# Kernel optimization log

Measured on AMD Instinct MI355X. Metric: run time of the kernel, lower is better.

The kernel has to match this reference:

```python
import math
import jax, jax.numpy as jnp
from jax import lax
import numpy as np

D_MODEL = 2048
BATCH = 4
SEQ = 2048
DEPTH = 1
DEC_BATCH = 128
DEC_SEQ = 1

A_CHUNK = 128
A_GROUP_DIM = 128
A_GROUPS = D_MODEL // A_GROUP_DIM
D_A = A_GROUPS * A_GROUP_DIM
B_HEADS = 16
B_HEAD_DIM = 128
D_B = B_HEADS * B_HEAD_DIM
CONV_W = 4
DELTA_CHUNK = 64
D_FF = 4 * D_MODEL
D_IN = 2 * D_A + 4 * D_B + 2 * B_HEADS + 2 * D_MODEL
ALPHA = (2.0 * DEPTH) ** 0.25
BETA_INIT = (8.0 * DEPTH) ** -0.25
LN_EPS = 1e-5
RMS_EPS = 1e-6


def layer_norm(x, g, b):
    xf = x.astype(jnp.float32)
    mu = jnp.mean(xf, axis=-1, keepdims=True)
    var = jnp.mean(jnp.square(xf - mu), axis=-1, keepdims=True)
    return ((xf - mu) * lax.rsqrt(var + LN_EPS) * g + b).astype(x.dtype)


def l2norm(x):
    xf = x.astype(jnp.float32)
    return (xf * lax.rsqrt(jnp.sum(jnp.square(xf), axis=-1, keepdims=True) + RMS_EPS)).astype(x.dtype)


def gated_rms_norm(o, z, w):
    of = o.astype(jnp.float32)
    of = of * lax.rsqrt(jnp.mean(jnp.square(of), axis=-1, keepdims=True) + RMS_EPS)
    return (of * w * jax.nn.silu(z.astype(jnp.float32))).astype(o.dtype)


def chunk_spatial_gate(u, v, w_s, b_s):
    b, t, _ = v.shape
    pad = (-t) % A_CHUNK
    nc = (t + pad) // A_CHUNK
    vp = jnp.pad(v, ((0, 0), (0, pad), (0, 0))).reshape(b, nc, A_CHUNK, A_GROUPS, A_GROUP_DIM)
    idx = jnp.arange(A_CHUNK)
    causal = idx[:, None] >= idx[None, :]
    w = jnp.where(causal[None], w_s, 0.0)
    mixed = jnp.einsum('gts,bcsgd->bctgd', w, vp) + jnp.transpose(b_s)[None, None, :, :, None]
    mixed = mixed.reshape(b, nc * A_CHUNK, D_A)[:, :t]
    return u * mixed.astype(u.dtype)


def gated_delta_rule(q, k, v, beta, g, s0):
    b, t, h, dk = q.shape
    dv = v.shape[-1]
    out_dtype = v.dtype
    pad = (-t) % DELTA_CHUNK
    nc = (t + pad) // DELTA_CHUNK

    def blocks(a):
        a = a.astype(jnp.float32)
        a = jnp.pad(a, [(0, 0), (0, pad)] + [(0, 0)] * (a.ndim - 2))
        a = a.reshape((b, nc, DELTA_CHUNK) + a.shape[2:])
        return jnp.moveaxis(a, 3, 1)

    q, k, v, beta, g = blocks(q), blocks(k), blocks(v), blocks(beta), blocks(g)
    gc = jnp.cumsum(g, axis=-1)
    idx = jnp.arange(DELTA_CHUNK)
    incl = idx[:, None] >= idx[None, :]
    strict = idx[:, None] > idx[None, :]
    decay = jnp.exp(jnp.where(incl, gc[..., :, None] - gc[..., None, :], -jnp.inf))
    kb = k * beta[..., None]
    vb = v * beta[..., None]
    n = jnp.where(strict, jnp.einsum('bhnid,bhnjd->bhnij', kb, k) * decay, 0.0)
    eye = jnp.eye(DELTA_CHUNK, dtype=jnp.float32)
    tmat = lax.linalg.triangular_solve(eye + n, jnp.broadcast_to(eye, n.shape),
                                       left_side=True, lower=True, unit_diagonal=True)
    w_val = jnp.einsum('bhnij,bhnje->bhnie', tmat, vb)
    k_cd = jnp.einsum('bhnij,bhnjd->bhnid', tmat, kb * jnp.exp(gc)[..., None])
    attn = jnp.einsum('bhnid,bhnjd->bhnij', q, k) * decay
    q_dec = q * jnp.exp(gc)[..., None]
    k_dec = k * jnp.exp(gc[..., -1:] - gc)[..., None]
    g_last = jnp.exp(gc[..., -1])
    xs = (jnp.moveaxis(w_val, 2, 0), jnp.moveaxis(k_cd, 2, 0), jnp.moveaxis(attn, 2, 0),
          jnp.moveaxis(q_dec, 2, 0), jnp.moveaxis(k_dec, 2, 0), jnp.moveaxis(g_last, 2, 0))

    def step(s, xc):
        w_c, kcd_c, attn_c, qd_c, kd_c, gl_c = xc
        v_new = w_c - jnp.einsum('bhid,bhde->bhie', kcd_c, s)
        o_c = jnp.einsum('bhid,bhde->bhie', qd_c, s) + jnp.einsum('bhij,bhje->bhie', attn_c, v_new)
        s = s * gl_c[..., None, None] + jnp.einsum('bhid,bhie->bhde', kd_c, v_new)
        return s, o_c

    s_fin, o = lax.scan(step, s0.astype(jnp.float32), xs)
    o = jnp.transpose(o, (1, 0, 3, 2, 4)).reshape(b, nc * DELTA_CHUNK, h, dv)[:, :t]
    return o.astype(out_dtype), s_fin.astype(s0.dtype)


def hybrid_layer(x, conv_buf, s0, w_in, w_s, b_s, ln_v_g, ln_v_b, w_conv, a_log, dt_bias, w_onorm,
                 w_proj_a, w_proj_b, w_o, ln1_g, ln1_b, w_up, w_down, ln2_g, ln2_b):
    b, t, _ = x.shape
    p = jnp.einsum('btd,de->bte', x, w_in)
    sizes = [D_A, D_A, 3 * D_B, D_B, B_HEADS, B_HEADS, D_MODEL, D_MODEL]
    points = [int(s) for s in np.cumsum(sizes)[:-1]]
    u, va, qkv, z, beta_logit, a_logit, gate_a, gate_b = jnp.split(p, points, axis=-1)
    u = jax.nn.gelu(u, approximate=False)
    va = layer_norm(jax.nn.gelu(va, approximate=False), ln_v_g, ln_v_b)
    y_a = chunk_spatial_gate(u, va, w_s, b_s)
    xp = jnp.concatenate([conv_buf.astype(qkv.dtype), qkv], axis=1)
    new_conv = xp[:, t:]
    acc = xp[:, 0:t] * w_conv[0]
    for j in range(1, CONV_W):
        acc = acc + xp[:, j:j + t] * w_conv[j]
    qkv_c = jax.nn.silu(acc)
    q, k, vb = jnp.split(qkv_c, 3, axis=-1)
    q = l2norm(q.reshape(b, t, B_HEADS, B_HEAD_DIM)) * (B_HEAD_DIM ** -0.5)
    k = l2norm(k.reshape(b, t, B_HEADS, B_HEAD_DIM))
    vb = vb.reshape(b, t, B_HEADS, B_HEAD_DIM)
    beta = jax.nn.sigmoid(beta_logit.astype(jnp.float32))
    g = -jnp.exp(a_log.astype(jnp.float32)) * jax.nn.softplus(a_logit.astype(jnp.float32) + dt_bias.astype(jnp.float32))
    o, s_new = gated_delta_rule(q, k, vb, beta, g, s0)
    y_b = gated_rms_norm(o, z.reshape(b, t, B_HEADS, B_HEAD_DIM), w_onorm).reshape(b, t, D_B)
    m = jax.nn.sigmoid(gate_a) * (y_a @ w_proj_a) + jax.nn.sigmoid(gate_b) * (y_b @ w_proj_b)
    x1 = layer_norm(ALPHA * x + m @ w_o, ln1_g, ln1_b)
    h = jnp.square(jax.nn.relu(x1 @ w_up)) @ w_down
    y = layer_norm(ALPHA * x1 + h, ln2_g, ln2_b)
    return y, va, new_conv, s_new


def setup_inputs(seed: int = 0) -> dict:
    key = jax.random.key(seed)
    ks = jax.random.split(key, 24)

    def nrm(k, shape, scale):
        return jax.random.normal(k, shape, jnp.float32) * scale

    x_prompt = nrm(ks[0], (BATCH, SEQ, D_MODEL), 1.0)
    x_sample = nrm(ks[1], (DEC_BATCH, DEC_SEQ, D_MODEL), 1.0)
    state_conv = nrm(ks[2], (DEPTH, DEC_BATCH, CONV_W - 1, 3 * D_B), 1.0)
    state_ssm = nrm(ks[3], (DEPTH, DEC_BATCH, B_HEADS, B_HEAD_DIM, B_HEAD_DIM), 0.1)
    w_in = nrm(ks[4], (DEPTH, D_MODEL, D_IN), D_MODEL ** -0.5)
    w_s = nrm(ks[5], (DEPTH, A_GROUPS, A_CHUNK, A_CHUNK), A_CHUNK ** -0.5)
    b_s = 1.0 + nrm(ks[6], (DEPTH, A_GROUPS, A_CHUNK), 0.01)
    ln_v_g = 1.0 + nrm(ks[7], (DEPTH, D_A), 0.02)
    ln_v_b = nrm(ks[8], (DEPTH, D_A), 0.02)
    w_conv = nrm(ks[9], (DEPTH, CONV_W, 3 * D_B), CONV_W ** -0.5)
    a_log = jnp.log(jax.random.uniform(ks[10], (DEPTH, B_HEADS), jnp.float32, minval=1.0, maxval=16.0))
    dt = jnp.exp(jax.random.uniform(ks[11], (DEPTH, B_HEADS), jnp.float32,
                                    minval=math.log(1e-3), maxval=math.log(1e-1)))
    dt_bias = dt + jnp.log(-jnp.expm1(-dt))
    w_onorm = 1.0 + nrm(ks[12], (DEPTH, B_HEAD_DIM), 0.02)
    w_proj_a = nrm(ks[13], (DEPTH, D_A, D_MODEL), D_A ** -0.5)
    w_proj_b = nrm(ks[14], (DEPTH, D_B, D_MODEL), D_B ** -0.5)
    w_o = nrm(ks[15], (DEPTH, D_MODEL, D_MODEL), BETA_INIT * D_MODEL ** -0.5)
    ln1_g = 1.0 + nrm(ks[16], (DEPTH, D_MODEL), 0.02)
    ln1_b = nrm(ks[17], (DEPTH, D_MODEL), 0.02)
    w_up = nrm(ks[18], (DEPTH, D_MODEL, D_FF), D_MODEL ** -0.5)
    w_down = nrm(ks[19], (DEPTH, D_FF, D_MODEL), BETA_INIT * D_FF ** -0.5)
    ln2_g = 1.0 + nrm(ks[20], (DEPTH, D_MODEL), 0.02)
    ln2_b = nrm(ks[21], (DEPTH, D_MODEL), 0.02)
    return {"x_prompt": x_prompt, "x_sample": x_sample, "state_conv": state_conv, "state_ssm": state_ssm,
            "w_in": w_in, "w_s": w_s, "b_s": b_s, "ln_v_g": ln_v_g, "ln_v_b": ln_v_b, "w_conv": w_conv,
            "a_log": a_log, "dt_bias": dt_bias, "w_onorm": w_onorm, "w_proj_a": w_proj_a,
            "w_proj_b": w_proj_b, "w_o": w_o, "ln1_g": ln1_g, "ln1_b": ln1_b, "w_up": w_up,
            "w_down": w_down, "ln2_g": ln2_g, "ln2_b": ln2_b}


def reference(x_prompt, x_sample, state_conv, state_ssm, w_in, w_s, b_s, ln_v_g, ln_v_b, w_conv, a_log,
              dt_bias, w_onorm, w_proj_a, w_proj_b, w_o, ln1_g, ln1_b, w_up, w_down, ln2_g, ln2_b):
    yp = x_prompt
    ys = x_sample
    bp = x_prompt.shape[0]
    conv_p, ssm_p, vrows_s, conv_s, ssm_s = [], [], [], [], []
    for l in range(DEPTH):
        lw = (w_in[l], w_s[l], b_s[l], ln_v_g[l], ln_v_b[l], w_conv[l], a_log[l], dt_bias[l], w_onorm[l],
              w_proj_a[l], w_proj_b[l], w_o[l], ln1_g[l], ln1_b[l], w_up[l], w_down[l], ln2_g[l], ln2_b[l])
        conv0 = jnp.zeros((bp, CONV_W - 1, 3 * D_B), x_prompt.dtype)
        ssm0 = jnp.zeros((bp, B_HEADS, B_HEAD_DIM, B_HEAD_DIM), x_prompt.dtype)
        yp, _, cp, sp = hybrid_layer(yp, conv0, ssm0, *lw)
        ys, vs, cs, ss = hybrid_layer(ys, state_conv[l], state_ssm[l], *lw)
        conv_p.append(cp)
        ssm_p.append(sp)
        vrows_s.append(vs)
        conv_s.append(cs)
        ssm_s.append(ss)
    new_conv_prompt = jnp.stack(conv_p)
    new_ssm_prompt = jnp.stack(ssm_p)
    new_gmlp_v_sample = jnp.stack(vrows_s)
    new_conv_sample = jnp.stack(conv_s)
    new_ssm_sample = jnp.stack(ssm_s)
    return (yp, ys, new_conv_prompt, new_ssm_prompt, new_gmlp_v_sample, new_conv_sample, new_ssm_sample)
```

## Files before the change

### kernel.hip

```cpp
#include <hip/hip_runtime.h>
#include <hip/hip_cooperative_groups.h>
#include <cstdio>
#include <cstdint>
namespace cg = cooperative_groups;

#define LAS __attribute__((address_space(3)))
typedef unsigned short bf16_t;
typedef short bf16x8 __attribute__((ext_vector_type(8)));
typedef short s16x4 __attribute__((ext_vector_type(4)));
typedef float f32x2 __attribute__((ext_vector_type(2)));
typedef float f32x4 __attribute__((ext_vector_type(4)));
typedef float f32x16 __attribute__((ext_vector_type(16)));
typedef unsigned u32x2 __attribute__((ext_vector_type(2)));
typedef unsigned u32x4 __attribute__((ext_vector_type(4)));

constexpr int DM = 2048, SEQ = 2048, NBP = 4, MP = 8192, MS = 128, MT = 8320, MPAD = 8448;
constexpr int N1 = 16640, DFF = 8192, DQKV = 6144;
constexpr float ALPHA = 1.189207115002721f, LN_EPS = 1e-5f, RMS_EPS = 1e-6f;
constexpr int LDS_BYTES = 160768;
constexpr size_t MiB = 1u << 20;
constexpr size_t WS_BG = 1 * MiB, WS_VSTAT = 3 * MiB, WS_GL = 6 * MiB;
constexpr size_t WS_WPT = 8 * MiB, WS_WOT = 24 * MiB, WS_U = 32 * MiB, WS_Z = 65 * MiB, WS_VA = 98 * MiB, WS_QKV = 131 * MiB;
constexpr size_t WS_GA = 230 * MiB, WS_GB = 263 * MiB, WS_W1T = 296 * MiB, WS_XB = 361 * MiB, WS_PS = 296 * MiB;
constexpr size_t WS_MTMP = 296 * MiB, WS_MB = 362 * MiB, WS_R1 = 395 * MiB, WS_H = 296 * MiB;
constexpr size_t WS_WUPT = 32 * MiB, WS_WDNT = 64 * MiB, WS_X1 = 131 * MiB, WS_X1B = 197 * MiB, WS_R2 = 230 * MiB;
constexpr size_t WS_PART = 472 * MiB;
constexpr size_t WS_END = 504 * MiB;
constexpr int PS_ITEM = 90112;
constexpr int PS_W = 0, PS_KCD = 32768, PS_QD = 49152, PS_KDT = 65536, PS_AT = 81920;
constexpr size_t O_YP = 0, O_YS = 16777216, O_CP = 17039360, O_SP = 17113088, O_GV = 18161664, O_CS = 18423808, O_SS = 20783104;

__device__ __forceinline__ unsigned pk2(float lo, float hi) { typedef __bf16 b2 __attribute__((ext_vector_type(2))); f32x2 v = {lo, hi}; b2 b = __builtin_convertvector(v, b2); return __builtin_bit_cast(unsigned, b); }
__device__ __forceinline__ float bf2f(unsigned short b) { return __uint_as_float((unsigned)b << 16); }
__device__ __forceinline__ float bflo(unsigned w) { return __uint_as_float(w << 16); }
__device__ __forceinline__ float bfhi(unsigned w) { return __uint_as_float(w & 0xffff0000u); }
__device__ __forceinline__ float sigmoidf_(float x) { return 1.0f / (1.0f + __expf(-x)); }
__device__ __forceinline__ float siluf_(float x) { return x / (1.0f + __expf(-x)); }
__device__ __forceinline__ float wave_sum(float v) {
#pragma unroll
    for (int o = 1; o < 64; o <<= 1) v += __shfl_xor(v, o);
    return v;
}
__device__ __forceinline__ void lds_barrier() { asm volatile("s_waitcnt lgkmcnt(0)\n\ts_barrier" ::: "memory"); }
__device__ __forceinline__ f32x2 gelu_pk(f32x2 v) {
    const f32x2 av = __builtin_elementwise_abs(v), d = av * 0.2316418882f + 1.0f;
    f32x2 t; t.x = __builtin_amdgcn_rcpf(d.x); t.y = __builtin_amdgcn_rcpf(d.y);
    f32x2 q = t * 0.5307027145f + (-0.7265760135f); q = q * t + 0.7107068705f; q = q * t + (-0.142248368f); q = q * t + 0.127414796f; q = q * t;
    const f32x2 s = (v * v) * (-0.72134752044f);
    f32x2 e; e.x = __builtin_amdgcn_exp2f(s.x); e.y = __builtin_amdgcn_exp2f(s.y);
    const f32x2 m = v * (q * e), r = v - m;
    f32x2 o; o.x = v.x < 0.f ? m.x : r.x; o.y = v.y < 0.f ? m.y : r.y; return o;
}
__device__ __forceinline__ f32x4 gelu4(f32x4 v) { f32x2 a = gelu_pk((f32x2){v[0], v[1]}), b = gelu_pk((f32x2){v[2], v[3]}); return (f32x4){a.x, a.y, b.x, b.y}; }

namespace pg8 {
constexpr int BM = 256, BK = 64, HALF = 128, HTB = HALF * BK * 2, STAGE_BYTES = 8 * HTB, NXCD = 8, WGM = 8;
__host__ __device__ __forceinline__ int lds_byte(int r, int c) { const int st = (r >> 4) * 2 + (c >> 5), rr = r & 15, cc = c & 31, ob = rr * 64 + cc * 2; return st * 1024 + (ob ^ (((ob >> 9) & 1) << 5)); }
__host__ __device__ __forceinline__ void stage_rc(int b, int& R, int& C) { const int st = b / 1024, sb = b % 1024, swz = sb ^ (((sb >> 9) & 1) << 5); R = (st >> 1) * 16 + swz / 64; C = (st & 1) * 32 + (swz % 64) / 2; }
__host__ __device__ __forceinline__ int perm32(int rho) { const int n = rho >> 4, i = rho & 15; return 8 * (i >> 2) + 4 * n + (i & 3); }
struct Unit { int pm, pn, k0, nt; };
struct Gemm { const bf16_t* A; const bf16_t* Bt; int M, N, K; };
struct Sched {
    int nM, nN, nwg, G, c, pairs, offM, offN, ntK;
    int split, sM, sNt, sSl, sNtK;
    __device__ void init(int nM_, int nN_, int G_, int c_, int pairs_, int offM_, int offN_, int ntK_) { nM = nM_; nN = nN_; nwg = nM * nN; G = G_; c = c_; pairs = pairs_; offM = offM_; offN = offN_; ntK = ntK_; split = 0; sM = 0; sNt = 0; sSl = 0; sNtK = 0; }
    __device__ void init_split(int sM_, int nN_, int slices, int ntk_slice, int G_, int c_, int pairs_, int offM_, int offN_) { init(1, nN_, G_, c_, pairs_, offM_, offN_, ntk_slice); split = 1; sM = sM_; sNt = nN_; sSl = slices; sNtK = ntk_slice; nwg = nN_ * slices * (pairs_ ? 2 : 1); }
    __device__ bool next(int i, Unit& u) const {
        if (split) {
            const int L = i * G + c; if (L >= nwg) return false;
            const int sl = L % sSl, r = L / sSl, pn = r % sNt, which = r / sNt;
            u.pm = sM + which * offM; u.pn = pn + which * offN; u.k0 = sl * sNtK; u.nt = sNtK; return true;
        }
        const int j = pairs ? (i >> 1) : i, which = pairs ? (i & 1) : 0;
        const long L = (long)j * G + c; if (L >= nwg) return false;
        int wgid = (int)L; { const int q = nwg / NXCD, r = nwg % NXCD, xcd = wgid % NXCD, off = wgid / NXCD; wgid = (xcd < r ? xcd * (q + 1) : r * (q + 1) + (xcd - r) * q) + off; }
        const int nig = WGM * nN, gid = wgid / nig, fm = gid * WGM, gsz = (nM - fm) < WGM ? (nM - fm) : WGM;
        u.pm = fm + ((wgid % nig) % gsz) + which * offM; u.pn = (wgid % nig) / gsz + which * offN; u.k0 = 0; u.nt = ntK; return true;
    }
};

template <class Epi>
__device__ __forceinline__ void gemm_phase(LAS unsigned char* lds, const Gemm g, const Sched& S, const Epi& E) {
// ... 201 lines not shown
struct Epi7 {
    bf16_t* H;
    __device__ __forceinline__ void operator()(const Acc& acc, const Unit& u, int wr, int wc, int fr, int fq) const {
        const int row0 = u.pm * 256 + wr * 64 + fr, col0 = u.pn * 256 + wc * 32 + 8 * fq;
#pragma unroll
        for (int ai = 0; ai < 2; ++ai)
#pragma unroll
            for (int m = 0; m < 4; ++m) { const size_t off = (size_t)(row0 + ai * 128 + m * 16) * DFF + col0;
#pragma unroll
                for (int bj = 0; bj < 2; ++bj) { f32x4 v0 = acc[ai][bj][m][0], v1 = acc[ai][bj][m][1];
#pragma unroll
                    for (int e = 0; e < 4; ++e) { const float a = fmaxf(v0[e], 0.f), b = fmaxf(v1[e], 0.f); v0[e] = a * a; v1[e] = b * b; }
                    store8bf(H + off + bj * 128, v0, v1); } }
    }
};

struct EpiSPart {
    float* part; int ld;
    __device__ __forceinline__ void operator()(const Acc& acc, const Unit& u, int wr, int wc, int fr, int fq) const {
        const int r0 = wr * 64 + fr, col0 = u.pn * 256 + wc * 32 + 8 * fq; float* base = part + (size_t)(u.k0 / u.nt) * 128 * ld;
#pragma unroll
        for (int m = 0; m < 4; ++m) { float* op = base + (size_t)(r0 + m * 16) * ld + col0;
#pragma unroll
            for (int bj = 0; bj < 2; ++bj) { *(f32x4*)(op + bj * 128) = acc[0][bj][m][0]; *(f32x4*)(op + bj * 128 + 4) = acc[0][bj][m][1]; } }
    }
};
struct EpiS4 {
    unsigned char* ws;
    __device__ __forceinline__ void operator()(const Acc& acc, const Unit& u, int wr, int wc, int fr, int fq) const {
        const int which = u.pm >= 33 ? 1 : 0; const int pn = u.pn - 8 * which;
        const bf16_t* gate = (const bf16_t*)(ws + (which ? WS_GB : WS_GA)); float* base = (float*)(ws + WS_PART) + (size_t)(which * 16 + u.k0 / u.nt) * 128 * DM;
        const int r0 = wr * 64 + fr, col0 = pn * 256 + wc * 32 + 8 * fq;
#pragma unroll
        for (int m = 0; m < 4; ++m) { const int r = r0 + m * 16;
#pragma unroll
            for (int bj = 0; bj < 2; ++bj) { const u32x4 gw = *(const u32x4*)(gate + (size_t)(MP + r) * DM + col0 + bj * 128);
                const f32x4 g0 = {bflo(gw.x), bfhi(gw.x), bflo(gw.y), bfhi(gw.y)}, g1 = {bflo(gw.z), bfhi(gw.z), bflo(gw.w), bfhi(gw.w)};
                float* op = base + (size_t)r * DM + col0 + bj * 128; *(f32x4*)op = acc[0][bj][m][0] * g0; *(f32x4*)(op + 4) = acc[0][bj][m][1] * g1; } }
    }
};

__device__ __forceinline__ void transpose_item(const float* W, int K, int N, bf16_t* WT, int dst_row0, LAS float* scr, int kb, int nb, int lane) {
    const int k0 = 64 * kb, n0 = 32 * nb;
#pragma unroll 8
    for (int i = 0; i < 32; ++i) { const int kk = 2 * i + (lane >> 5); scr[kk * 33 + (lane & 31)] = W[(size_t)(k0 + kk) * N + n0 + (lane & 31)]; }
    asm volatile("s_waitcnt lgkmcnt(0)" ::: "memory");
    const int c = lane & 7;
#pragma unroll
    for (int j = 0; j < 4; ++j) { const int n = (lane >> 3) + 8 * j; const LAS float* s = scr + (8 * c) * 33 + n;
        u32x4 o; o.x = pk2(s[0 * 33], s[1 * 33]); o.y = pk2(s[2 * 33], s[3 * 33]); o.z = pk2(s[4 * 33], s[5 * 33]); o.w = pk2(s[6 * 33], s[7 * 33]);
        *(u32x4*)(WT + (size_t)(dst_row0 + n) * K + k0 + 8 * c) = o; }
    asm volatile("s_waitcnt lgkmcnt(0)" ::: "memory");
}
__device__ __forceinline__ void transpose64(const float* W, int N, bf16_t* WT, int K, int k0, int n0, int dst_row0, LAS float* scr, int lane) {
    f32x4 v[16];
    const float* src = W + (size_t)(k0 + (lane >> 4)) * N + n0 + (lane & 15) * 4;
#pragma unroll
    for (int t = 0; t < 16; ++t) v[t] = *(const f32x4*)(src + (size_t)(4 * t) * N);
#pragma unroll
    for (int t = 0; t < 16; ++t) { LAS float* d = scr + (4 * t + (lane >> 4)) * 65 + (lane & 15) * 4; d[0] = v[t][0]; d[1] = v[t][1]; d[2] = v[t][2]; d[3] = v[t][3]; }
    asm volatile("s_waitcnt lgkmcnt(0)" ::: "memory");
    const int c = lane & 7;
#pragma unroll
    for (int j = 0; j < 8; ++j) { const int n = (lane >> 3) + 8 * j; const LAS float* s = scr + (8 * c) * 65 + n;
        u32x4 o; o.x = pk2(s[0 * 65], s[1 * 65]); o.y = pk2(s[2 * 65], s[3 * 65]); o.z = pk2(s[4 * 65], s[5 * 65]); o.w = pk2(s[6 * 65], s[7 * 65]);
        *(u32x4*)(WT + (size_t)(dst_row0 + n) * K + k0 + 8 * c) = o; }
    asm volatile("s_waitcnt lgkmcnt(0)" ::: "memory");
}
__device__ __forceinline__ void ln_row(const float* src, const float* g, const float* b, float* dstf, bf16_t* dstb, int lane, int nparts = 0, size_t pstride = 0, const float* res = nullptr) {
    f32x4 v[8]; float s = 0.f;
    if (nparts == 0) {
#pragma unroll
        for (int j = 0; j < 8; ++j) v[j] = *(const f32x4*)(src + (lane + 64 * j) * 4);
    } else {
#pragma unroll
        for (int j = 0; j < 8; ++j) v[j] = *(const f32x4*)(res + (lane + 64 * j) * 4) * ALPHA;
        for (int sl = 0; sl < nparts; ++sl) {
#pragma unroll
            for (int j = 0; j < 8; ++j) v[j] += *(const f32x4*)(src + (size_t)sl * pstride + (lane + 64 * j) * 4);
        }
    }
#pragma unroll
    for (int j = 0; j < 8; ++j) s += (v[j][0] + v[j][1]) + (v[j][2] + v[j][3]);
    const float mean = wave_sum(s) * (1.f / DM); float s2 = 0.f;
#pragma unroll
    for (int j = 0; j < 8; ++j) { v[j] = v[j] - mean; s2 += (v[j][0] * v[j][0] + v[j][1] * v[j][1]) + (v[j][2] * v[j][2] + v[j][3] * v[j][3]); }
    const float rstd = 1.0f / sqrtf(wave_sum(s2) * (1.f / DM) + LN_EPS);
#pragma unroll
    for (int j = 0; j < 8; ++j) { const int c = (lane + 64 * j) * 4; const f32x4 gg = *(const f32x4*)(g + c), bb = *(const f32x4*)(b + c); const f32x4 y = v[j] * rstd * gg + bb;
        if (dstf) *(f32x4*)(dstf + c) = y;
        if (dstb) { u32x2 w; w.x = pk2(y[0], y[1]); w.y = pk2(y[2], y[3]); *(u32x2*)(dstb + c) = w; } }
}

__device__ __forceinline__ void ln_row_b(const bf16_t* src, const float* g, const float* b, float* dstf, bf16_t* dstb, int lane) {
    float v[4][8]; float s = 0.f;
#pragma unroll
    for (int j = 0; j < 4; ++j) { const u32x4 w = *(const u32x4*)(src + (lane + 64 * j) * 8);
        v[j][0] = bflo(w.x); v[j][1] = bfhi(w.x); v[j][2] = bflo(w.y); v[j][3] = bfhi(w.y); v[j][4] = bflo(w.z); v[j][5] = bfhi(w.z); v[j][6] = bflo(w.w); v[j][7] = bfhi(w.w);
#pragma unroll
        for (int e = 0; e < 8; ++e) s += v[j][e]; }
    const float mean = wave_sum(s) * (1.f / DM); float s2 = 0.f;
#pragma unroll
    for (int j = 0; j < 4; ++j)
#pragma unroll
        for (int e = 0; e < 8; ++e) { v[j][e] -= mean; s2 += v[j][e] * v[j][e]; }
    const float rstd = 1.0f / sqrtf(wave_sum(s2) * (1.f / DM) + LN_EPS);
#pragma unroll
    for (int j = 0; j < 4; ++j) { const int c = (lane + 64 * j) * 8; const f32x4 g0 = *(const f32x4*)(g + c), g1 = *(const f32x4*)(g + c + 4), b0 = *(const f32x4*)(b + c), b1 = *(const f32x4*)(b + c + 4);
        const f32x4 y0 = (f32x4){v[j][0], v[j][1], v[j][2], v[j][3]} * rstd * g0 + b0, y1 = (f32x4){v[j][4], v[j][5], v[j][6], v[j][7]} * rstd * g1 + b1;
        if (dstf) { *(f32x4*)(dstf + c) = y0; *(f32x4*)(dstf + c + 4) = y1; }
        if (dstb) store8bf(dstb + c, y0, y1); }
}

__device__ __forceinline__ void prescan_item(const Params& p, LAS unsigned char* lds, int it) {
    const int tid = threadIdx.x, wid = tid >> 6, lane = tid & 63;
    const int bh = it >> 5, n = it & 31, b = bh >> 4, h = bh & 15, t0 = n * 64, mrow0 = b * SEQ + t0;
    LAS bf16_t* Kb = (LAS bf16_t*)(lds);
    LAS bf16_t* Qb = (LAS bf16_t*)(lds + 17408);
    LAS float* NfT = (LAS float*)(lds + 34816);
    LAS bf16_t* KdT = (LAS bf16_t*)(lds + 52224);
    LAS bf16_t* VbT = (LAS bf16_t*)(lds + 70656);
    LAS bf16_t* KbgT = (LAS bf16_t*)(lds + 89088);
    LAS bf16_t* Tb = (LAS bf16_t*)(lds + 107520);
    LAS float* sm_beta = (LAS float*)(lds + 116736);
    LAS float* sm_gc = sm_beta + 64;
    LAS float* Wc = (LAS float*)(lds + 117248);
    LAS float* OH = (LAS float*)(lds + 123392);
    unsigned char* ps = p.ws + WS_PS + (size_t)it * PS_ITEM;
    const float* bg = (const float*)(p.ws + WS_BG);
    const bf16_t* qkv = (const bf16_t*)(p.ws + WS_QKV);
    const int ri = tid >> 3, c0 = (tid & 7) * 16;
    u32x4 raw[3][4][2];
    {
        const unsigned char* qb = (const unsigned char*)qkv;
#pragma unroll
        for (int j = 0; j < 4; ++j) {
            const int tt = t0 + ri - 3 + j, ttc = tt < 0 ? 0 : tt;
            const unsigned off = (unsigned)(((b * SEQ + ttc) * DQKV + h * 128 + c0) * 2);
#pragma unroll
            for (int sec = 0; sec < 2; ++sec) {
                u32x4 a0 = *(const u32x4*)(qb + (size_t)(off + sec * 4096u)), a1 = *(const u32x4*)(qb + (size_t)(off + sec * 4096u + 16u));
                if (tt < 0) { a0 = (u32x4){0u, 0u, 0u, 0u}; a1 = (u32x4){0u, 0u, 0u, 0u}; }
                raw[sec][j][0] = a0; raw[sec][j][1] = a1;
            }
        }
    }
#pragma unroll
    for (int k = 0; k < 3; ++k) { const int idx = tid + 512 * k, j = idx / 384, rem = idx % 384; Wc[idx] = p.w_conv[(size_t)j * DQKV + (rem >> 7) * DM + h * 128 + (rem & 127)]; }
    if (tid >= 384) OH[tid - 384] = (tid == 384 + 64) ? 1.f : 0.f;
    if (wid == 0) {
        const float be = bg[(size_t)(mrow0 + lane) * 32 + h]; float g = bg[(size_t)(mrow0 + lane) * 32 + 16 + h];
#pragma unroll
        for (int o = 1; o < 64; o <<= 1) { const float t = __shfl_up(g, o); if (lane >= o) g += t; }
        sm_beta[lane] = be; sm_gc[lane] = g;
        if (lane == 63) ((float*)(p.ws + WS_GL))[it] = __expf(g);
    }
    lds_barrier();
    {
        const int i = ri;
        const int isw = i ^ ((tid & 7) << 3);
        const float gci = sm_gc[i], bei = sm_beta[i], gcl = sm_gc[63];
        const float eg = __expf(gci), ekd = __expf(gcl - gci);
#pragma unroll
        for (int sec = 0; sec < 3; ++sec) {
            float vals[16];
            asm volatile("" ::: "memory"); __builtin_amdgcn_sched_barrier(0);
            if (sec == 1) {
// ... 62 lines not shown
#pragma unroll
        for (int nj = 0; nj < 4; ++nj) {
            f32x4 acc = {0.f, 0.f, 0.f, 0.f};
            if (nj <= mi) {
#pragma unroll
                for (int s = 0; s < 4; ++s) { const bf16x8 bfr = *(const LAS bf16x8*)(Kb + (16 * nj + fr) * 136 + 32 * s + 8 * fq); acc = __builtin_amdgcn_mfma_f32_16x16x32_bf16(af[s], bfr, acc, 0, 0, 0); }
            }
            const int jj = 16 * nj + fr; const float gcj = sm_gc[jj];
            if (mat == 0) { f32x4 o;
#pragma unroll
                for (int j = 0; j < 4; ++j) { const int i = 16 * mi + 4 * fq + j; const float dec = __expf(fminf(sm_gc[i] - gcj, 0.f)); o[j] = (i > jj) ? sm_beta[i] * acc[j] * dec : 0.f; }
                *(LAS f32x4*)(NfT + jj * 68 + 16 * mi + 4 * fq) = o;
            } else {
#pragma unroll
                for (int j = 0; j < 4; ++j) { const int i = 16 * mi + 4 * fq + j; const float dec = __expf(fminf(sm_gc[i] - gcj, 0.f));
                    ((bf16_t*)(ps + PS_AT))[i * 64 + jj] = (bf16_t)(pk2((i >= jj) ? acc[j] * dec : 0.f, 0.f) & 0xffffu); }
            }
        }
    }
    lds_barrier();
    if (tid < 128) {
        const int c = tid >> 1, half = tid & 1; f32x2 r2[16];
        const LAS float* ohp = OH + 64 - c + 4 * half;
#pragma unroll
        for (int li = 0; li < 8; ++li) { r2[2 * li] = (f32x2){ohp[8 * li], ohp[8 * li + 1]}; r2[2 * li + 1] = (f32x2){ohp[8 * li + 2], ohp[8 * li + 3]}; }
        const LAS float* nb = NfT + half * 4;
#pragma unroll
        for (int j = 0; j < 63; ++j) {
            const int jc = j >> 2, lj = jc >> 1, ej = j & 3;
            const float xm = (ej & 2) ? ((ej & 1) ? r2[2 * lj + 1].y : r2[2 * lj + 1].x) : ((ej & 1) ? r2[2 * lj].y : r2[2 * lj].x);
            const float xo = __shfl_xor(xm, 1);
            const float xj = ((jc & 1) == half) ? xm : xo;
            const f32x2 xj2 = {xj, xj};
#pragma unroll
            for (int li = lj; li < 8; ++li) {
                f32x4 nv = *(const LAS f32x4*)(nb + j * 68 + 8 * li);
                if (li == lj) {
                    const int rowb = 4 * (2 * li + half);
#pragma unroll
                    for (int e = 0; e < 4; ++e) nv[e] = (rowb + e > j) ? nv[e] : 0.f;
                }
                r2[2 * li] = r2[2 * li] - (f32x2){nv[0], nv[1]} * xj2; r2[2 * li + 1] = r2[2 * li + 1] - (f32x2){nv[2], nv[3]} * xj2;
            }
            asm volatile("" ::: "memory"); __builtin_amdgcn_sched_barrier(0);
        }
#pragma unroll
        for (int li = 0; li < 8; ++li) { const int rb = 4 * (2 * li + half);
            Tb[(rb) * 72 + c] = (bf16_t)(pk2(r2[2 * li].x, 0.f) & 0xffffu); Tb[(rb + 1) * 72 + c] = (bf16_t)(pk2(r2[2 * li].y, 0.f) & 0xffffu);
            Tb[(rb + 2) * 72 + c] = (bf16_t)(pk2(r2[2 * li + 1].x, 0.f) & 0xffffu); Tb[(rb + 3) * 72 + c] = (bf16_t)(pk2(r2[2 * li + 1].y, 0.f) & 0xffffu); }
    } else if (tid >= 256) {
        const int t2 = tid - 256; bf16_t* kd = (bf16_t*)(ps + PS_KDT);
#pragma unroll
        for (int k = 0; k < 4; ++k) { const int q = t2 + 256 * k, row = q >> 3, cc = q & 7; *(u32x4*)(kd + row * 64 + cc * 8) = *(const LAS u32x4*)(KdT + row * 72 + (cc ^ ((row >> 4) & 7)) * 8); }
    }
    lds_barrier();
    {
        const int fr = lane & 15, fq = lane >> 4;
        float* wout = (float*)(ps + PS_W); bf16_t* kout = (bf16_t*)(ps + PS_KCD);
        bf16x8 tf[4][2];
#pragma unroll
        for (int mi = 0; mi < 4; ++mi)
#pragma unroll
            for (int s = 0; s < 2; ++s) tf[mi][s] = *(const LAS bf16x8*)(Tb + (16 * mi + fr) * 72 + 32 * s + 8 * fq);
#pragma unroll
        for (int t = 0; t < 2; ++t) {
            const int ni = wid * 2 + t;
            const bf16x8 b0 = *(const LAS bf16x8*)(VbT + (16 * ni + fr) * 72 + 8 * (fq ^ (ni & 7))), b1 = *(const LAS bf16x8*)(VbT + (16 * ni + fr) * 72 + 8 * ((4 + fq) ^ (ni & 7)));
#pragma unroll
            for (int mi = 0; mi < 4; ++mi) {
                f32x4 acc = {0.f, 0.f, 0.f, 0.f};
                acc = __builtin_amdgcn_mfma_f32_16x16x32_bf16(tf[mi][0], b0, acc, 0, 0, 0);
                acc = __builtin_amdgcn_mfma_f32_16x16x32_bf16(tf[mi][1], b1, acc, 0, 0, 0);
                if (ni < 8) {
                    const int e = 16 * ni + fr; const unsigned wb = (unsigned)((e >> 5) * 1024 + (fq >> 1) * 128 + (fq & 1) * 32 + (e & 31));
                    unsigned* w32 = (unsigned*)wout + wb + (unsigned)((mi >> 1) * 512 + (mi & 1) * 256);
                    w32[0] = pk2(acc[0], acc[1]); w32[64] = pk2(acc[2], acc[3]);
                } else {
                    const unsigned kb_ = (unsigned)(4 * fq * 128 + 16 * (ni - 8) + fr);
#pragma unroll
                    for (int j = 0; j < 4; ++j) kout[kb_ + (unsigned)((16 * mi + j) * 128)] = (bf16_t)(pk2(-acc[j], 0.f) & 0xffffu);
                }
                asm volatile("" ::: "memory"); __builtin_amdgcn_sched_barrier(0);
            }
        }
    }
    lds_barrier();
}

__device__ __forceinline__ bf16x8 packs(const f32x16& x, int s) {
    u32x4 w; w.x = pk2(x[8 * s], x[8 * s + 1]); w.y = pk2(x[8 * s + 2], x[8 * s + 3]); w.z = pk2(x[8 * s + 4], x[8 * s + 5]); w.w = pk2(x[8 * s + 6], x[8 * s + 7]); return __builtin_bit_cast(bf16x8, w);
}
__device__ __forceinline__ bf16x8 ldA2(const LAS bf16_t* p) { const u32x2 a = *(const LAS u32x2*)p, b = *(const LAS u32x2*)(p + 8); u32x4 w = {a.x, a.y, b.x, b.y}; return __builtin_bit_cast(bf16x8, w); }
#define MFMA32(a, b, c) __builtin_amdgcn_mfma_f32_32x32x16_bf16((a), (b), (c), 0, 0, 0)
__device__ __forceinline__ int crow(int reg, int hh) { return (reg & 3) + 8 * (reg >> 2) + 4 * hh; }

__device__ __forceinline__ void scan_stage(const unsigned char* src, LAS unsigned char* bb, int t2) {
    constexpr int O_KCD = 0, O_QD = 16896, O_KDT = 33792, O_AT = 51200;
#pragma unroll
    for (int half = 0; half < 2; ++half) {
        u32x4 stg[7];
#pragma unroll
        for (int k = 0; k < 7; ++k) stg[k] = *(const u32x4*)(src + (size_t)(t2 + 256 * (7 * half + k)) * 16);
#pragma unroll
        for (int k = 0; k < 7; ++k) { const int kk = 7 * half + k, q = t2 + 256 * kk; LAS unsigned char* d_;
            if (kk < 4) d_ = bb + O_KCD + (q >> 4) * 264 + (q & 15) * 16; else if (kk < 8) d_ = bb + O_QD + ((q - 1024) >> 4) * 264 + (q & 15) * 16;
            else if (kk < 12) d_ = bb + O_KDT + ((q - 2048) >> 3) * 136 + (q & 7) * 16; else d_ = bb + O_AT + ((q - 3072) >> 3) * 136 + (q & 7) * 16;
// ... 309 lines not shown
__device__ __forceinline__ unsigned char* opq(unsigned char* q) { asm volatile("" : "+s"(q)); return q; }
__global__ void __launch_bounds__(512, 2) mega_fwd(Params p) {
    extern __shared__ __attribute__((aligned(16))) unsigned char smem[];
    LAS unsigned char* lds = (LAS unsigned char*)smem;
    cg::grid_group grid = cg::this_grid();
    const int tid = threadIdx.x, wid = tid >> 6, lane = tid & 63, G = gridDim.x, blk = blockIdx.x;
    unsigned char* ws = p.ws;
#ifndef PHMASK
#define PHMASK 0x3ff
#endif
#define IN(k) (((PHMASK >> (k)) & 1) && p.ph_lo <= (k) && (k) < p.ph_hi)
#define SEAM(k) do { if (IN(k) && IN((k) + 1)) { if (p.coop == 2) grid.sync(); else xcd_barrier(xbar); } } while (0)
    volatile LAS unsigned* xst = (volatile LAS unsigned*)(lds + 160000);
    if (tid < 2) xst[tid] = 0u;
    __syncthreads();
    const XcdBarrier xbar = xcd_barrier_post((unsigned*)ws, xst);

    if (IN(0)) { unsigned char* ws = opq(p.ws);
        LAS float* scr = (LAS float*)(lds + wid * 16640);
        const int gw = blk * 8 + wid, NGW = G * 8;
        constexpr int I_IN = 32 * 256, I_BG = 32, I_P = 32 * 32, NIT = I_IN + I_BG + 3 * I_P;
        for (int it = gw; it < NIT; it += NGW) {
            int r = it;
            if (r < I_IN) { const int kb = r >> 8, nb = r & 255; const int n0 = nb < 192 ? 64 * nb : 12320 + 64 * (nb - 192); const int drow = nb < 192 ? n0 : n0 - 32;
                transpose64(p.w_in, 16416, (bf16_t*)(ws + WS_W1T), DM, 64 * kb, n0, drow, scr, lane); continue; }
            r -= I_IN;
            if (r < I_BG) { transpose_item(p.w_in, DM, 16416, (bf16_t*)(ws + WS_W1T), 16384, scr, r, 384, lane); continue; }
            r -= I_BG;
            if (r < I_P) { transpose64(p.w_proj_a, DM, (bf16_t*)(ws + WS_WPT), DM, 64 * (r >> 5), 64 * (r & 31), 64 * (r & 31), scr, lane); continue; } r -= I_P;
            if (r < I_P) { transpose64(p.w_proj_b, DM, (bf16_t*)(ws + WS_WPT), DM, 64 * (r >> 5), 64 * (r & 31), DM + 64 * (r & 31), scr, lane); continue; } r -= I_P;
            transpose64(p.w_o, DM, (bf16_t*)(ws + WS_WOT), DM, 64 * (r >> 5), 64 * (r & 31), 64 * (r & 31), scr, lane);
        }
        bf16_t* xb = (bf16_t*)(ws + WS_XB);
#pragma unroll 4
        for (size_t q = (size_t)blk * 512 + tid; q < (size_t)MPAD * DM / 8; q += (size_t)G * 512) {
            const size_t e = q * 8; const int row = (int)(e / DM);
            u32x4 o = {0u, 0u, 0u, 0u};
            if (row < MT) { const float* src = row < MP ? p.x_prompt + e : p.x_sample + (e - (size_t)MP * DM); const f32x4 a = *(const f32x4*)src, c2 = *(const f32x4*)(src + 4);
                o.x = pk2(a[0], a[1]); o.y = pk2(a[2], a[3]); o.z = pk2(c2[0], c2[1]); o.w = pk2(c2[2], c2[3]); }
            *(u32x4*)(xb + e) = o;
        }
        bf16_t* w1 = (bf16_t*)(ws + WS_W1T);
        for (size_t q = (size_t)blk * 512 + tid; q < (size_t)224 * DM / 8; q += (size_t)G * 512) *(u32x4*)(w1 + (size_t)16416 * DM + q * 8) = (u32x4){0u, 0u, 0u, 0u};
    }
    SEAM(0);
    if (IN(1)) { unsigned char* ws = opq(p.ws);
        pg8::Gemm g{(const bf16_t*)(ws + WS_XB), (const bf16_t*)(ws + WS_W1T), MPAD, N1, DM};
        pg8::Sched S; S.init(33, 65, G, blk, 0, 0, 0, 32);
        Epi1 E{ws, p.a_log, p.dt_bias};
        pg8::gemm_phase<Epi1>(lds, g, S, E);
    }
    SEAM(1);
    if (IN(2)) { unsigned char* ws = opq(p.ws);
        for (int it = blk; it < 2048; it += G) prescan_item(p, lds, it);
    }
    SEAM(2);
    if (IN(3)) { unsigned char* ws = opq(p.ws);
        const bool split = G > 64;
        if (blk < 64) { for (int bh = blk; bh < 64; bh += (split ? 64 : G)) scan_bh(p, lds, bh); }
        if (!split || blk >= 64) {
            const int oi = split ? blk - 64 : blk, on = split ? G - 64 : G;
            const bf16_t* qkv = (const bf16_t*)(ws + WS_QKV);
            for (int q = oi * 512 + tid; q < NBP * 3 * DQKV / 4; q += on * 512) { const int e = q * 4, col = e % DQKV, j = (e / DQKV) % 3, bb = e / (3 * DQKV);
                const u32x2 r = *(const u32x2*)(qkv + (size_t)(bb * SEQ + SEQ - 3 + j) * DQKV + col); *(f32x4*)(p.out + O_CP + e) = (f32x4){bflo(r.x), bfhi(r.x), bflo(r.y), bfhi(r.y)}; }
#pragma unroll 2
            for (int q = oi * 512 + tid; q < MS * 3 * DQKV / 4; q += on * 512) { const int e = q * 4, col = e % DQKV, j = (e / DQKV) % 3, bb = e / (3 * DQKV); f32x4 v;
                if (j < 2) v = *(const f32x4*)(p.state_conv + (size_t)(bb * 3 + j + 1) * DQKV + col);
                else { const u32x2 r = *(const u32x2*)(qkv + (size_t)(MP + bb) * DQKV + col); v = (f32x4){bflo(r.x), bfhi(r.x), bflo(r.y), bfhi(r.y)}; }
                *(f32x4*)(p.out + O_CS + e) = v; }
            const float* vstat = (const float*)(ws + WS_VSTAT); const bf16_t* VA = (const bf16_t*)(ws + WS_VA); bf16_t* U = (bf16_t*)(ws + WS_U);
            for (int row = oi * 8 + wid; row < MS; row += on * 8) { const int m = MP + row;
                const f32x2 st = lane < 32 ? *(const f32x2*)(vstat + (size_t)m * 64 + 2 * lane) : (f32x2){0.f, 0.f};
                const float s = wave_sum(st.x), s2 = wave_sum(st.y);
                const float mu = s * (1.f / DM), var = fmaxf(s2 * (1.f / DM) - mu * mu, 0.f), rs = 1.0f / sqrtf(var + LN_EPS);
#pragma unroll
                for (int k = 0; k < 8; ++k) { const int cc = (lane + 64 * k) * 4, gg = cc >> 7;
                    const u32x2 va = *(const u32x2*)(VA + (size_t)m * DM + cc); const f32x4 lg = *(const f32x4*)(p.ln_v_g + cc), lb = *(const f32x4*)(p.ln_v_b + cc);
                    f32x4 vn = {bflo(va.x), bfhi(va.x), bflo(va.y), bfhi(va.y)}; vn = (vn - mu) * rs * lg + lb;
                    *(f32x4*)(p.out + O_GV + (size_t)row * DM + cc) = vn;
                    const float w00 = p.w_s[(size_t)gg * 16384], bs0 = p.b_s[gg * 128];
                    bf16_t* up = U + (size_t)m * DM + cc; const u32x2 uw = *(const u32x2*)up;
                    *(u32x2*)up = (u32x2){pk2(bflo(uw.x) * (w00 * vn[0] + bs0), bfhi(uw.x) * (w00 * vn[1] + bs0)), pk2(bflo(uw.y) * (w00 * vn[2] + bs0), bfhi(uw.y) * (w00 * vn[3] + bs0))}; }
            }
        }
        {
            unsigned* qctr = (unsigned*)ws + 3584;
            volatile LAS int* slot = (volatile LAS int*)(lds + 160016);
            if (tid == 0) { slot[0] = (int)__hip_atomic_fetch_add(qctr, 1u, __ATOMIC_RELAXED, __HIP_MEMORY_SCOPE_AGENT); slot[1] = (int)__hip_atomic_fetch_add(qctr, 1u, __ATOMIC_RELAXED, __HIP_MEMORY_SCOPE_AGENT); }
            lds_barrier();
            int cur = slot[0], nxt = slot[1], par = 0;
            f32x4 Sr[8], Sn[8];
            if (cur < 2048) sample_prefetch(p, cur, Sr);
            lds_barrier();
            while (cur < 3072) {
                unsigned tick = 0u;
                if (tid == 0) tick = __hip_atomic_fetch_add(qctr, 1u, __ATOMIC_RELAXED, __HIP_MEMORY_SCOPE_AGENT);
                if (nxt < 2048) sample_prefetch(p, nxt, Sn);
                if (cur < 2048) sample_item(p, lds, cur, Sr); else mixerA_item(p, lds, cur - 2048);
                if (tid == 0) slot[par] = (int)tick;
                lds_barrier();
                const int nn = slot[par]; par ^= 1;
#pragma unroll
                for (int i = 0; i < 8; ++i) Sr[i] = Sn[i];
                cur = nxt; nxt = nn;
            }
        }
    }
    SEAM(3);
    if (IN(4)) { unsigned char* ws = opq(p.ws);
        pg8::Gemm g{(const bf16_t*)(ws + WS_U), (const bf16_t*)(ws + WS_WPT), 2 * MPAD, 2 * DM, DM};
        { pg8::Sched S; S.init(32, 8, G, blk, 1, 33, 8, 32); Epi4 E{ws}; pg8::gemm_phase<Epi4>(lds, g, S, E); }
        { pg8::Sched S; S.init_split(32, 8, 16, 2, G, blk, 1, 33, 8); EpiS4 E{ws}; pg8::gemm_phase<EpiS4>(lds, g, S, E); }
    }
    SEAM(4);
    if (IN(5)) { unsigned char* ws = opq(p.ws);
        {
            const float* part = (const float*)(ws + WS_PART); bf16_t* MB = (bf16_t*)(ws + WS_MB);
            for (int q = blk * 512 + tid; q < MS * DM / 4; q += G * 512) { f32x4 v = *(const f32x4*)(part + 4 * q);
#pragma unroll 8
                for (int sl = 1; sl < 32; ++sl) v += *(const f32x4*)(part + (size_t)sl * MS * DM + 4 * q);
                *(u32x2*)(MB + (size_t)MP * DM + 4 * q) = (u32x2){pk2(v[0], v[1]), pk2(v[2], v[3])}; }
        }
        pg8::Gemm g{(const bf16_t*)(ws + WS_MB), (const bf16_t*)(ws + WS_WOT), MPAD, DM, DM};
        { pg8::Sched S; S.init(32, 8, G, blk, 0, 0, 0, 32); EpiRes E{p.x_prompt, nullptr, (bf16_t*)(ws + WS_R1)}; pg8::gemm_phase<EpiRes>(lds, g, S, E); }
        xcd_barrier(xbar);
        { pg8::Sched S; S.init_split(32, 8, 16, 2, G, blk, 0, 0, 0); EpiSPart E{(float*)(ws + WS_PART), DM}; pg8::gemm_phase<EpiSPart>(lds, g, S, E); }
    }
    SEAM(5);
    if (IN(6)) { unsigned char* ws = opq(p.ws);
        const int gw = blk * 8 + wid, NGW = G * 8;
        for (int m = gw; m < MT; m += NGW) {
            if (m < MP) ln_row_b((const bf16_t*)(ws + WS_R1) + (size_t)m * DM, p.ln1_g, p.ln1_b, nullptr, (bf16_t*)(ws + WS_X1B) + (size_t)m * DM, lane);
            else ln_row((const float*)(ws + WS_PART) + (size_t)(m - MP) * DM, p.ln1_g, p.ln1_b, (float*)(ws + WS_X1) + (size_t)m * DM, (bf16_t*)(ws + WS_X1B) + (size_t)m * DM, lane, 16, (size_t)MS * DM, p.x_sample + (size_t)(m - MP) * DM);
        }
        LAS float* scr = (LAS float*)(lds + wid * 16640);
        for (int it = gw; it < 8192; it += NGW) {
            if (it < 4096) transpose64(p.w_up, DFF, (bf16_t*)(ws + WS_WUPT), DM, 64 * (it >> 7), 64 * (it & 127), 64 * (it & 127), scr, lane);
            else { const int r = it - 4096; transpose64(p.w_down, DM, (bf16_t*)(ws + WS_WDNT), DFF, 64 * (r >> 5), 64 * (r & 31), 64 * (r & 31), scr, lane); }
        }
    }
    SEAM(6);
    if (IN(7)) { unsigned char* ws = opq(p.ws);
        pg8::Gemm g{(const bf16_t*)(ws + WS_X1B), (const bf16_t*)(ws + WS_WUPT), MPAD, DFF, DM};
        { pg8::Sched S; S.init(32, 32, G, blk, 0, 0, 0, 32); Epi7 E{(bf16_t*)(ws + WS_H)}; pg8::gemm_phase<Epi7>(lds, g, S, E); }
        { pg8::Sched S; S.init_split(32, 32, 8, 4, G, blk, 0, 0, 0); EpiSPart E{(float*)(ws + WS_PART), DFF}; pg8::gemm_phase<EpiSPart>(lds, g, S, E); }
    }
    SEAM(7);
    if (IN(8)) { unsigned char* ws = opq(p.ws);
        {
            const float* part = (const float*)(ws + WS_PART); bf16_t* H = (bf16_t*)(ws + WS_H);
            for (int q = blk * 512 + tid; q < MS * DFF / 4; q += G * 512) { f32x4 v = *(const f32x4*)(part + 4 * q);
#pragma unroll
                for (int sl = 1; sl < 8; ++sl) v += *(const f32x4*)(part + (size_t)sl * MS * DFF + 4 * q);
#pragma unroll
                for (int e = 0; e < 4; ++e) { const float a = fmaxf(v[e], 0.f); v[e] = a * a; }
                *(u32x2*)(H + (size_t)MP * DFF + 4 * q) = (u32x2){pk2(v[0], v[1]), pk2(v[2], v[3])}; }
        }
        pg8::Gemm g{(const bf16_t*)(ws + WS_H), (const bf16_t*)(ws + WS_WDNT), MPAD, DM, DFF};
        { pg8::Sched S; S.init(32, 8, G, blk, 0, 0, 0, 128); EpiRes E{nullptr, (const bf16_t*)(ws + WS_X1B), (bf16_t*)(ws + WS_R2)}; pg8::gemm_phase<EpiRes>(lds, g, S, E); }
        xcd_barrier(xbar);
        { pg8::Sched S; S.init_split(32, 8, 32, 4, G, blk, 0, 0, 0); EpiSPart E{(float*)(ws + WS_PART), DM}; pg8::gemm_phase<EpiSPart>(lds, g, S, E); }
    }
    SEAM(8);
    if (IN(9)) { unsigned char* ws = opq(p.ws);
        const int gw = blk * 8 + wid, NGW = G * 8;
        for (int m = gw; m < MT; m += NGW) {
            if (m < MP) ln_row_b((const bf16_t*)(ws + WS_R2) + (size_t)m * DM, p.ln2_g, p.ln2_b, p.out + (size_t)m * DM, nullptr, lane);
            else ln_row((const float*)(ws + WS_PART) + (size_t)(m - MP) * DM, p.ln2_g, p.ln2_b, p.out + (size_t)m * DM, nullptr, lane, 32, (size_t)MS * DM, (const float*)(ws + WS_X1) + (size_t)m * DM);
        }
    }
#undef IN
#undef SEAM
}

extern "C" void kernel_launch(void* const* d_in, const int* in_sizes, int n_in, void* d_out, int out_size, void* d_ws, size_t ws_size, hipStream_t stream) {
    static int grid = 0;
    if (grid == 0) {
        int dev = 0, cus = 0, per_cu = 0;
        if (n_in != 22 || ws_size < WS_END) { fprintf(stderr, "kernel_launch: unexpected inputs (n_in %d, ws %zu)\n", n_in, ws_size); grid = -1; return; }
        hipGetDevice(&dev);
        hipDeviceGetAttribute(&cus, hipDeviceAttributeMultiprocessorCount, dev);
        if (hipFuncSetAttribute((const void*)mega_fwd, hipFuncAttributeMaxDynamicSharedMemorySize, LDS_BYTES) != hipSuccess) { fprintf(stderr, "kernel_launch: hipFuncSetAttribute failed\n"); grid = -1; return; }
        if (hipOccupancyMaxActiveBlocksPerMultiprocessor(&per_cu, (const void*)mega_fwd, 512, LDS_BYTES) != hipSuccess || per_cu < 1) { fprintf(stderr, "kernel_launch: occupancy query says %d\n", per_cu); per_cu = 1; }
        (void)hipGetLastError();
        grid = cus;
    }
    if (grid < 0) return;
    Params p{};
    const float** pp = (const float**)&p;
// ... 8 lines not shown
```

Baseline: 1.742 ms.

## Overlap FFN weight transposes with the delta-rule prescan phase

```diff
diff --git a/kernel.hip b/kernel.hip
--- a/kernel.hip
+++ b/kernel.hip
@@ -23,11 +23,12 @@
 constexpr size_t WS_WPT = 8 * MiB, WS_WOT = 24 * MiB, WS_U = 32 * MiB, WS_Z = 65 * MiB, WS_VA = 98 * MiB, WS_QKV = 131 * MiB;
 constexpr size_t WS_GA = 230 * MiB, WS_GB = 263 * MiB, WS_W1T = 296 * MiB, WS_XB = 361 * MiB, WS_PS = 296 * MiB;
 constexpr size_t WS_MTMP = 296 * MiB, WS_MB = 362 * MiB, WS_R1 = 395 * MiB, WS_H = 296 * MiB;
-constexpr size_t WS_WUPT = 32 * MiB, WS_WDNT = 64 * MiB, WS_X1 = 131 * MiB, WS_X1B = 197 * MiB, WS_R2 = 230 * MiB;
-constexpr size_t WS_PART = 472 * MiB;
+constexpr size_t WS_WUPT = 440 * MiB, WS_WDNT = 472 * MiB,
+     WS_X1 = 131 * MiB, WS_X1B = 197 * MiB, WS_R2 = 230 * MiB;
+constexpr size_t WS_PART = 98 * MiB;
 constexpr size_t WS_END = 504 * MiB;
-constexpr int PS_ITEM = 90112;
-constexpr int PS_W = 0, PS_KCD = 32768, PS_QD = 49152, PS_KDT = 65536, PS_AT = 81920;
+constexpr int PS_ITEM = 73728;
+constexpr int PS_W = 0, PS_KCD = 16384, PS_QD = 32768, PS_KDT = 49152, PS_AT = 65536;
 constexpr size_t O_YP = 0, O_YS = 16777216, O_CP = 17039360, O_SP = 17113088, O_GV = 18161664, O_CS = 18423808, O_SS = 20783104;
 
 __device__ __forceinline__ unsigned pk2(float lo, float hi) { typedef __bf16 b2 __attribute__((ext_vector_type(2))); f32x2 v = {lo, hi}; b2 b = __builtin_convertvector(v, b2); return __builtin_bit_cast(unsigned, b); }
@@ -335,6 +336,22 @@
         *(u32x4*)(WT + (size_t)(dst_row0 + n) * K + k0 + 8 * c) = o; }
     asm volatile("s_waitcnt lgkmcnt(0)" ::: "memory");
 }
+__device__ __forceinline__ void transpose_item_fast(const float* W, int K, int N, bf16_t* WT, int dst_row0, LAS float* scr, int kb, int nb, int lane) {
+    const int k0 = 64 * kb, n0 = 32 * nb;
+    float v[32];
+    const float* src = W + (size_t)(k0 + (lane >> 5)) * N + n0 + (lane & 31);
+#pragma unroll
+    for (int i = 0; i < 32; ++i) v[i] = src[(size_t)(2 * i) * N];
+#pragma unroll
+    for (int i = 0; i < 32; ++i) scr[(2 * i + (lane >> 5)) * 33 + (lane & 31)] = v[i];
+    asm volatile("s_waitcnt lgkmcnt(0)" ::: "memory");
+    const int c = lane & 7;
+#pragma unroll
+    for (int j = 0; j < 4; ++j) { const int n = (lane >> 3) + 8 * j; const LAS float* s = scr + (8 * c) * 33 + n;
+        u32x4 o; o.x = pk2(s[0 * 33], s[1 * 33]); o.y = pk2(s[2 * 33], s[3 * 33]); o.z = pk2(s[4 * 33], s[5 * 33]); o.w = pk2(s[6 * 33], s[7 * 33]);
+        *(u32x4*)(WT + (size_t)(dst_row0 + n) * K + k0 + 8 * c) = o; }
+    asm volatile("s_waitcnt lgkmcnt(0)" ::: "memory");
+}
 __device__ __forceinline__ void transpose64(const float* W, int N, bf16_t* WT, int K, int k0, int n0, int dst_row0, LAS float* scr, int lane) {
     f32x4 v[16];
     const float* src = W + (size_t)(k0 + (lane >> 4)) * N + n0 + (lane & 15) * 4;
@@ -395,7 +412,7 @@
         if (dstb) store8bf(dstb + c, y0, y1); }
 }
 
-__device__ __forceinline__ void prescan_item(const Params& p, LAS unsigned char* lds, int it) {
+__device__ __forceinline__ void prescan_item(const Params& p, LAS unsigned char* lds, int it, int cvt_base) {
     const int tid = threadIdx.x, wid = tid >> 6, lane = tid & 63;
     const int bh = it >> 5, n = it & 31, b = bh >> 4, h = bh & 15, t0 = n * 64, mrow0 = b * SEQ + t0;
     LAS bf16_t* Kb = (LAS bf16_t*)(lds);
@@ -564,6 +581,13 @@
         const int t2 = tid - 256; bf16_t* kd = (bf16_t*)(ps + PS_KDT);
 #pragma unroll
         for (int k = 0; k < 4; ++k) { const int q = t2 + 256 * k, row = q >> 3, cc = q & 7; *(u32x4*)(kd + row * 64 + cc * 8) = *(const LAS u32x4*)(KdT + row * 72 + (cc ^ ((row >> 4) & 7)) * 8); }
+        if (cvt_base >= 0) {
+            LAS float* scr = (LAS float*)(lds + 124928 + (wid - 4) * 8448);
+#pragma unroll 1
+            for (int r = 0; r < 2; ++r) { const int t = cvt_base + (wid - 4) * 2 + r;
+                if (t < 8192) transpose_item_fast(p.w_up, DM, DFF, (bf16_t*)(p.ws + WS_WUPT), 32 * (t & 255), scr, t >> 8, t & 255, lane);
+                else { const int u = t - 8192; transpose_item_fast(p.w_down, DFF, DM, (bf16_t*)(p.ws + WS_WDNT), 32 * (u & 63), scr, u >> 6, u & 63, lane); } }
+        }
     }
     lds_barrier();
     {
@@ -979,7 +1003,7 @@
     }
     SEAM(1);
     if (IN(2)) { unsigned char* ws = opq(p.ws);
-        for (int it = blk; it < 2048; it += G) prescan_item(p, lds, it);
+        { int k = 0; for (int it = blk; it < 2048; it += G, ++k) prescan_item(p, lds, it, (G == 256 && k < 8) ? blk * 64 + k * 8 : -1); }
     }
     SEAM(2);
     if (IN(3)) { unsigned char* ws = opq(p.ws);
@@ -1061,7 +1085,7 @@
             else ln_row((const float*)(ws + WS_PART) + (size_t)(m - MP) * DM, p.ln1_g, p.ln1_b, (float*)(ws + WS_X1) + (size_t)m * DM, (bf16_t*)(ws + WS_X1B) + (size_t)m * DM, lane, 16, (size_t)MS * DM, p.x_sample + (size_t)(m - MP) * DM);
         }
         LAS float* scr = (LAS float*)(lds + wid * 16640);
-        for (int it = gw; it < 8192; it += NGW) {
+        if (G != 256) for (int it = gw; it < 8192; it += NGW) {
             if (it < 4096) transpose64(p.w_up, DFF, (bf16_t*)(ws + WS_WUPT), DM, 64 * (it >> 7), 64 * (it & 127), 64 * (it & 127), scr, lane);
             else { const int r = it - 4096; transpose64(p.w_down, DM, (bf16_t*)(ws + WS_WDNT), DFF, 64 * (r >> 5), 64 * (r & 31), 64 * (r & 31), scr, lane); }
         }
```

Measured after the change: 1.707 ms. -2.0%, faster.
